# Optimization experiments

Measured on AMD Instinct MI355X. Metric: run time of the kernel, lower is better.

## Reference

```python
import jax, jax.numpy as jnp
from jax import lax
import numpy as np

D_MODEL = 2048
BATCH = 8
SEQ = 2048
DEPTH = 4

GRID_W = 64
CTX_LEN = 256
EPS = 1e-6

CONV_W = 4
CONV_LEFT = 2

LRU_WIDTH = D_MODEL // 2
LRU_BLOCKS = 16
LRU_BLOCK = LRU_WIDTH // LRU_BLOCKS
LRU_C = 8.0

HEAD_DIM = 128
ATT_HEADS = D_MODEL // 256
ATT_KV_HEADS = 2
ATT_GROUP = ATT_HEADS // ATT_KV_HEADS
ATT_WIDTH = ATT_HEADS * HEAD_DIM
KV_WIDTH = ATT_KV_HEADS * HEAD_DIM
WINDOW = 128
ATT_BLOCK = 128
ROPE_THETA = 10000.0

SSD_WIDTH = D_MODEL // 2
SSD_HEAD_DIM = 64
SSD_HEADS = SSD_WIDTH // SSD_HEAD_DIM
SSD_GROUPS = 2
SSD_HPG = SSD_HEADS // SSD_GROUPS
SSD_STATE = 128
SSD_CHUNK = 128
SSD_BC = SSD_GROUPS * SSD_STATE
SSD_CONV_CH = SSD_WIDTH + 2 * SSD_BC

MIX_WIDTH = LRU_WIDTH + ATT_WIDTH + SSD_WIDTH
IN_SIZES = (LRU_WIDTH, LRU_WIDTH, ATT_WIDTH, KV_WIDTH, KV_WIDTH, ATT_WIDTH, SSD_CONV_CH, SSD_WIDTH, SSD_HEADS)
IN_WIDTH = sum(IN_SIZES)


def rmsnorm(x, w):
    xf = x.astype(jnp.float32)
    y = xf * lax.rsqrt(jnp.mean(xf * xf, axis=-1, keepdims=True) + EPS)
    return (y * w.astype(jnp.float32)).astype(x.dtype)


def modulation(cond, ada_w, ada_b):
    m = jax.nn.silu(cond) @ ada_w + ada_b
    return jnp.split(m, 3, axis=-1)


def split_cols(p):
    idx, acc = [], 0
    for s in IN_SIZES[:-1]:
        acc += s
        idx.append(acc)
    return jnp.split(p, idx, axis=-1)


def dwconv_centred(x, w, b):
    ch = x.shape[-1]
    y = lax.conv_general_dilated(x, w[:, None, :], window_strides=(1,),
                                 padding=[(CONV_LEFT, CONV_W - 1 - CONV_LEFT)],
                                 dimension_numbers=('NWC', 'WIO', 'NWC'),
                                 feature_group_count=ch)
    return y + b


def maybe_flip(t, rev):
    return jnp.flip(t, axis=1) if rev else t


def rope_2d(n_lat):
    rows = n_lat // GRID_W
    row = jnp.repeat(jnp.arange(rows), GRID_W).astype(jnp.float32)
    col = jnp.tile(jnp.arange(GRID_W), rows).astype(jnp.float32)
    n_freq = HEAD_DIM // 4
    inv = ROPE_THETA ** (-jnp.arange(n_freq, dtype=jnp.float32) / n_freq)
    ang = jnp.concatenate([row[:, None] * inv, col[:, None] * inv], axis=-1)
    return jnp.cos(ang), jnp.sin(ang)


def apply_rope(x, cos, sin):
    x1, x2 = jnp.split(x, 2, axis=-1)
    c = cos[None, :, None, :].astype(x.dtype)
    s = sin[None, :, None, :].astype(x.dtype)
    return jnp.concatenate([x1 * c - x2 * s, x1 * s + x2 * c], axis=-1)


def linear_scan(a, b, reverse):
    def combine(l, r):
        al, bl = l
        ar, br = r
        return al * ar, ar * bl + br
    _, h = lax.associative_scan(combine, (a, b), axis=1, reverse=reverse)
    return h


def rglru_scan(xc, w_a, b_a, w_x, b_x, lam, h0, reverse):
    bsz, L, W = xc.shape
    xf = xc.astype(jnp.float32)
    xb = xf.reshape(bsz, L, LRU_BLOCKS, LRU_BLOCK)
    r = jax.nn.sigmoid(jnp.einsum('blhi,hij->blhj', xb, w_a.astype(jnp.float32)).reshape(bsz, L, W) + b_a)
    i = jax.nn.sigmoid(jnp.einsum('blhi,hij->blhj', xb, w_x.astype(jnp.float32)).reshape(bsz, L, W) + b_x)
    log_a = -LRU_C * r * jax.nn.softplus(-lam.astype(jnp.float32))
    a = jnp.exp(log_a)
    b = jnp.sqrt(-jnp.expm1(2.0 * log_a)) * (i * xf)
    first = L - 1 if reverse else 0
    b = b.at[:, first].add(a[:, first] * h0)
    h = linear_scan(a, b, reverse)
    h_last = h[:, 0] if reverse else h[:, -1]
    return h, h_last


def rglru_mixer(xc, xl, conv_w, conv_b, ga_w, ga_b, gx_w, gx_b, lam):
    xc = dwconv_centred(xc, conv_w, conv_b)
    xl = dwconv_centred(xl, conv_w, conv_b)
    bsz = xl.shape[0]
    outs_c, outs_l = [], []
    for d, rev in enumerate((False, True)):
        h0 = jnp.zeros((bsz, LRU_WIDTH), jnp.float32)
        h_c, hc_last = rglru_scan(xc, ga_w[d], ga_b[d], gx_w[d], gx_b[d], lam[d], h0, rev)
        h_l, _ = rglru_scan(xl, ga_w[d], ga_b[d], gx_w[d], gx_b[d], lam[d], hc_last, rev)
        outs_c.append(h_c)
        outs_l.append(h_l)
    return (outs_c[0] + outs_c[1]).astype(xc.dtype), (outs_l[0] + outs_l[1]).astype(xl.dtype)


def window_attention(qc, kc, vc, ql, kl, vl, sink):
    bsz, S = ql.shape[:2]
    C = kc.shape[1]
    nb = S // ATT_BLOCK
    scale = HEAD_DIM ** -0.5
    sink_f = sink.astype(jnp.float32).reshape(ATT_KV_HEADS, ATT_GROUP)
    qb = ql.reshape(bsz, nb, ATT_BLOCK, ATT_KV_HEADS, ATT_GROUP, HEAD_DIM)
    pad = ((0, 0), (ATT_BLOCK, ATT_BLOCK), (0, 0), (0, 0))
    kp = jnp.pad(kl, pad).reshape(bsz, nb + 2, ATT_BLOCK, ATT_KV_HEADS, HEAD_DIM)
    vp = jnp.pad(vl, pad).reshape(bsz, nb + 2, ATT_BLOCK, ATT_KV_HEADS, HEAD_DIM)
    kb = jnp.concatenate([kp[:, :-2], kp[:, 1:-1], kp[:, 2:]], axis=2)
    vb = jnp.concatenate([vp[:, :-2], vp[:, 1:-1], vp[:, 2:]], axis=2)
    s_lat = jnp.einsum('bnqkgd,bnjkd->bnkgqj', qb, kb).astype(jnp.float32) * scale
    s_ctx = jnp.einsum('bnqkgd,bckd->bnkgqc', qb, kc).astype(jnp.float32) * scale
    qpos = jnp.arange(nb)[:, None] * ATT_BLOCK + jnp.arange(ATT_BLOCK)[None]
    kpos = jnp.arange(nb)[:, None] * ATT_BLOCK - ATT_BLOCK + jnp.arange(3 * ATT_BLOCK)[None]
    rel = qpos[:, :, None] - kpos[:, None, :]
    valid = (jnp.abs(rel) <= WINDOW) & (kpos[:, None, :] >= 0) & (kpos[:, None, :] < S)
    s_lat = jnp.where(valid[None, :, None, None], s_lat, -jnp.inf)
    sink_l = jnp.broadcast_to(sink_f[None, None, :, :, None, None], s_lat.shape[:-1] + (1,))
    p = jax.nn.softmax(jnp.concatenate([s_lat, s_ctx, sink_l], axis=-1), axis=-1)
    nk = 3 * ATT_BLOCK
    p_lat = p[..., :nk].astype(vl.dtype)
    p_ctx = p[..., nk:nk + C].astype(vl.dtype)
    o_l = jnp.einsum('bnkgqj,bnjkd->bnqkgd', p_lat, vb) + jnp.einsum('bnkgqc,bckd->bnqkgd', p_ctx, vc)
    o_l = o_l.reshape(bsz, S, ATT_WIDTH)
    qcg = qc.reshape(bsz, C, ATT_KV_HEADS, ATT_GROUP, HEAD_DIM)
    s_cc = jnp.einsum('bqkgd,bckd->bkgqc', qcg, kc).astype(jnp.float32) * scale
    sink_c = jnp.broadcast_to(sink_f[None, :, :, None, None], s_cc.shape[:-1] + (1,))
    pc = jax.nn.softmax(jnp.concatenate([s_cc, sink_c], axis=-1), axis=-1)[..., :C].astype(vc.dtype)
    o_c = jnp.einsum('bkgqc,bckd->bqkgd', pc, vc).reshape(bsz, C, ATT_WIDTH)
    return o_c, o_l


def ssd_chunked(x, dt, A, Bm, Cm, h0):
    bsz, L = x.shape[:2]
    Q = SSD_CHUNK
    nc = L // Q
    G, R = SSD_GROUPS, SSD_HPG
    x = x.astype(jnp.float32).reshape(bsz, nc, Q, G, R, SSD_HEAD_DIM)
    dt = dt.reshape(bsz, nc, Q, G, R)
    Bm = Bm.astype(jnp.float32).reshape(bsz, nc, Q, G, SSD_STATE)
    Cm = Cm.astype(jnp.float32).reshape(bsz, nc, Q, G, SSD_STATE)
    Acs = jnp.cumsum(dt * A.reshape(G, R), axis=2)
    A_last = Acs[:, :, -1]
    seg = Acs[:, :, :, None] - Acs[:, :, None, :]
    tril = jnp.tril(jnp.ones((Q, Q), bool))[:, :, None, None]
    decay = jnp.exp(jnp.where(tril, seg, -jnp.inf))
    CB = jnp.einsum('bcign,bcjgn->bcijg', Cm, Bm)
    Wm = CB[..., None] * decay * dt[:, :, None]
    y_diag = jnp.einsum('bcijgr,bcjgrp->bcigrp', Wm, x)
    w_state = jnp.exp(A_last[:, :, None] - Acs) * dt
    states = jnp.einsum('bcjgn,bcjgrp->bcgrpn', Bm, x * w_state[..., None])
    def step(h, inp):
        dec, st = inp
        return jnp.exp(dec)[..., None, None] * h + st, h
    h_final, h_in = lax.scan(step, h0, (jnp.moveaxis(A_last, 1, 0), jnp.moveaxis(states, 1, 0)))
    h_in = jnp.moveaxis(h_in, 0, 1)
    y_off = jnp.einsum('bcign,bcgrpn->bcigrp', Cm, h_in) * jnp.exp(Acs)[..., None]
    y = (y_diag + y_off).reshape(bsz, L, SSD_HEADS, SSD_HEAD_DIM)
    return y, h_final


def ssd_prep(xbc, conv_w, conv_b):
    xbc = jax.nn.silu(dwconv_centred(xbc, conv_w, conv_b))
    xs, Bm, Cm = jnp.split(xbc, [SSD_WIDTH, SSD_WIDTH + SSD_BC], axis=-1)
    bsz, L = xs.shape[:2]
    return (xs.reshape(bsz, L, SSD_HEADS, SSD_HEAD_DIM),
            Bm.reshape(bsz, L, SSD_GROUPS, SSD_STATE),
            Cm.reshape(bsz, L, SSD_GROUPS, SSD_STATE))


def ssd_mixer(xbc_c, z_c, dt_c, xbc_l, z_l, dt_l, conv_w, conv_b, dt_bias, A_log, D_skip, norm_w):
    xc, Bc, Cc = ssd_prep(xbc_c, conv_w, conv_b)
    xl, Bl, Cl = ssd_prep(xbc_l, conv_w, conv_b)
    bsz = xl.shape[0]
    Df = D_skip.astype(jnp.float32)[:, None]
    y_c = Df * xc.astype(jnp.float32)
    y_l = Df * xl.astype(jnp.float32)
    for d, rev in enumerate((False, True)):
        A = -jnp.exp(A_log[d].astype(jnp.float32))
        dtc = jax.nn.softplus(dt_c.astype(jnp.float32) + dt_bias[d])
        dtl = jax.nn.softplus(dt_l.astype(jnp.float32) + dt_bias[d])
        h0 = jnp.zeros((bsz, SSD_GROUPS, SSD_HPG, SSD_HEAD_DIM, SSD_STATE), jnp.float32)
        yc_d, hc = ssd_chunked(maybe_flip(xc, rev), maybe_flip(dtc, rev), A,
                               maybe_flip(Bc, rev), maybe_flip(Cc, rev), h0)
        yl_d, _ = ssd_chunked(maybe_flip(xl, rev), maybe_flip(dtl, rev), A,
                              maybe_flip(Bl, rev), maybe_flip(Cl, rev), hc)
        y_c = y_c + maybe_flip(yc_d, rev)
        y_l = y_l + maybe_flip(yl_d, rev)
    y_c = y_c.reshape(bsz, -1, SSD_WIDTH).astype(xbc_c.dtype)
    y_l = y_l.reshape(bsz, -1, SSD_WIDTH).astype(xbc_l.dtype)
    return rmsnorm(y_c * jax.nn.silu(z_c), norm_w), rmsnorm(y_l * jax.nn.silu(z_l), norm_w)

# ... rest of the reference not shown
```

## Files before the change

kernel.hip:

```cpp
#include <hip/hip_runtime.h>
#include <hip/hip_cooperative_groups.h>
#include <cstdio>
#include <cstdint>
namespace cg = cooperative_groups;
#define DUP_X1A 0
#define DUP_X1B 0
#define DUP_ATT 0
#define DUP_X3A 0
#define DUP_X3B 0
#define DUP_G1 0
#define DUP_P0 0
#define DUP_NORM 0
#define DUP_SYNC 0
#define DUP_E1 0
#define DUP_SWEEP1 0
#define DUP_G2 0
#define DUP_QK 0
#define E1SEL 0
#define DUP_SWEEP 0
#define DUP_STATES 0
#define DUP_FINAL 0
#define AMODE 0
#define FMODE 0
#define DUP_X1Q 0
#define DUP_ATTQ 0
#define DUP_X3Q 0

__device__ __forceinline__ int tidx() { int t = (int)threadIdx.x; asm volatile("" : "+v"(t)); return t; }

namespace pg8 {
#define PG8_LAS __attribute__((address_space(3)))
typedef unsigned short bf16_t;
typedef short bf16x8 __attribute__((ext_vector_type(8)));
typedef float f32x4 __attribute__((ext_vector_type(4)));
typedef unsigned u32x4 __attribute__((ext_vector_type(4)));
constexpr int BM = 256, BK = 64, HALF = 128, HTB = HALF * BK * 2  , STAGE_BYTES = 8 * HTB, NXCD = 8, WGM = 8;

__host__ __device__ __forceinline__ int lds_byte(int r, int c) { const int st = (r >> 4) * 2 + (c >> 5), rr = r & 15, cc = c & 31, ob = rr * 64 + cc * 2; return st * 1024 + (ob ^ (((ob >> 9) & 1) << 5)); }
__host__ __device__ __forceinline__ void stage_rc(int b, int& R, int& C) { const int st = b / 1024, sb = b % 1024, swz = sb ^ (((sb >> 9) & 1) << 5); R = (st >> 1) * 16 + swz / 64; C = (st & 1) * 32 + (swz % 64) / 2; }
__host__ __device__ __forceinline__ int perm32(int rho) { const int n = rho >> 4, i = rho & 15; return 8 * (i >> 2) + 4 * n + (i & 3); }

struct Unit { int pm, pn; };
struct Gemm { const bf16_t* A; const bf16_t* Bt; int M, N, K; };

struct Order {
    int nM, nN, nwg, G, c, skipctx;
    __device__ void init(int nM_, int nN_, int G_, int c_, int skip_) { nM = nM_; nN = nN_; nwg = nM * nN; G = G_; c = c_; skipctx = skip_; }
    __device__ bool next(int i, Unit& u) const {
        const long L = (long)i * G + c; if (L >= nwg) return false;
        int wgid = (int)L; { const int q = nwg / NXCD, r = nwg % NXCD, xcd = wgid % NXCD, off = wgid / NXCD; wgid = (xcd < r ? xcd * (q + 1) : r * (q + 1) + (xcd - r) * q) + off; }
        const int nig = WGM * nN, gid = wgid / nig, fm = gid * WGM, gsz = (nM - fm) < WGM ? (nM - fm) : WGM;
        int pm = fm + ((wgid % nig) % gsz); u.pn = (wgid % nig) / gsz;
        if (skipctx) pm = (pm >> 3) * 9 + 1 + (pm & 7);
        u.pm = pm; return true;
    }
    __device__ __forceinline__ void a_ready(const Unit&) const {}
    __device__ __forceinline__ void done(const Unit&) const {}
};
typedef __bf16 bf16x2_t __attribute__((ext_vector_type(2)));
typedef float f32x2_t __attribute__((ext_vector_type(2)));
__device__ __forceinline__ unsigned cvt_pk_bf16(float lo, float hi) { f32x2_t v = {lo, hi}; bf16x2_t b = __builtin_convertvector(v, bf16x2_t); return __builtin_bit_cast(unsigned, b); }

template <class Epi, class Sched>
__device__ __forceinline__ void gemm_phase(PG8_LAS unsigned char* lds, const Gemm g, const Sched& S, const Epi& E) {
    const int tid = tidx(), wid = __builtin_amdgcn_readfirstlane(tid >> 6), lane = tid & 63, wr = wid >> 2, wc = wid & 3, fr = lane & 15, fq = lane >> 4;
    const int K = g.K, nt = K / BK;
    unsigned voffA[2], voffB[2];
#pragma unroll
    for (int i = 0; i < 2; ++i) { int R, C; stage_rc(tid * 16 + i * 8192, R, C); const int Rb = Epi::PERM ? ((R & ~31) + perm32(R & 31)) : R;
        voffA[i] = (unsigned)(R * K + C) * 2u; voffB[i] = (unsigned)(Rb * K + C) * 2u; }
    const size_t kstep = (size_t)(BK * 2);
    const size_t hstep = (size_t)HALF * K * 2;
    const size_t tstep = 2 * hstep;
    const unsigned ldsw = (unsigned)wid * 1024u;
    const int aoff = lds_byte(wr * 64 + fr, fq * 8), boff = lds_byte(wc * 32 + fr, fq * 8);
#define PG8_SA(b, h) (((b) * 2 + (h)) * HTB)
#define PG8_SB(b, h) ((4 + (b) * 2 + (h)) * HTB)
#define PG8_STAGE(bufoff, gbase, voff) do { _Pragma("unroll") for (int _i = 0; _i < 2; ++_i) \
        __builtin_amdgcn_global_load_lds((const unsigned*)((const char*)(gbase) + (voff)[_i]), (PG8_LAS unsigned*)(lds + (bufoff) + ldsw + _i * 8192), 16, 0, 0); } while (0)
#define PG8_LDA(dst, b, h) do { _Pragma("unroll") for (int m = 0; m < 4; ++m) _Pragma("unroll") for (int k = 0; k < 2; ++k) dst[m][k] = *(const PG8_LAS bf16x8*)(lds + PG8_SA(b, h) + aoff + m * 2048 + k * 1024); } while (0)
#define PG8_LDB(dst, b, h) do { _Pragma("unroll") for (int n = 0; n < 2; ++n) _Pragma("unroll") for (int k = 0; k < 2; ++k) dst[n][k] = *(const PG8_LAS bf16x8*)(lds + PG8_SB(b, h) + boff + n * 2048 + k * 1024); } while (0)
#define PG8_MMA(ai, bj, At, Bt) do { __builtin_amdgcn_s_setprio(1); _Pragma("unroll") for (int m = 0; m < 4; ++m) _Pragma("unroll") for (int n = 0; n < 2; ++n) _Pragma("unroll") for (int k = 0; k < 2; ++k) \
        acc[ai][bj][m][n] = __builtin_amdgcn_mfma_f32_16x16x32_bf16(Bt[n][k], At[m][k], acc[ai][bj][m][n], 0, 0, 0); __builtin_amdgcn_s_setprio(0); } while (0)
#define PG8_WAIT_V(n) asm volatile("s_waitcnt vmcnt(" #n ")" ::: "memory")
#define PG8_WAIT_L(n) asm volatile("s_waitcnt lgkmcnt(" #n ")" ::: "memory")
#define PG8_BAR __builtin_amdgcn_s_barrier()
#define PG8_SCHED __builtin_amdgcn_sched_barrier(0)
    Unit cur, nxt; int ui = 0;
    if (!S.next(0, cur)) return;
    f32x4 acc[2][2][4][2];
#pragma unroll
    for (int a = 0; a < 2; ++a)
#pragma unroll
        for (int b = 0; b < 2; ++b)
#pragma unroll
            for (int m = 0; m < 4; ++m)
#pragma unroll
                for (int n = 0; n < 2; ++n) acc[a][b][m][n] = (f32x4){0.f, 0.f, 0.f, 0.f};
    bf16x8 At[4][2], B0[2][2], B1[2][2];
    const char* cA = (const char*)g.A + (size_t)cur.pm * tstep; const char* cB = (const char*)g.Bt + (size_t)cur.pn * tstep;
    S.a_ready(cur);
    PG8_STAGE(PG8_SB(0, 0), cB, voffB); PG8_STAGE(PG8_SA(0, 0), cA, voffA); PG8_STAGE(PG8_SB(0, 1), cB + hstep, voffB); PG8_STAGE(PG8_SA(0, 1), cA + hstep, voffA);
    if (wr == 1) PG8_BAR;
    PG8_WAIT_V(4); PG8_BAR;
    PG8_STAGE(PG8_SB(1, 0), cB + kstep, voffB); PG8_STAGE(PG8_SA(1, 0), cA + kstep, voffA); PG8_STAGE(PG8_SB(1, 1), cB + hstep + kstep, voffB);
    PG8_WAIT_V(6); PG8_BAR;
    for (;;) {
        const bool has_next = S.next(ui + 1, nxt);
        const char* nA = has_next ? (const char*)g.A + (size_t)nxt.pm * tstep : cA; const char* nB = has_next ? (const char*)g.Bt + (size_t)nxt.pn * tstep : cB;
        for (int t = 0; t < nt; t += 2) {
            const bool last = (t == nt - 2);
            const char* a1 = cA + (size_t)(t + 1) * kstep;
            const char* a2 = last ? nA : cA + (size_t)(t + 2) * kstep; const char* b2 = last ? nB : cB + (size_t)(t + 2) * kstep;
            const char* a3 = a2 + kstep; const char* b3 = b2 + kstep;
            if (last && has_next) S.a_ready(nxt);
            PG8_LDB(B0, 0, 0); PG8_SCHED; PG8_LDA(At, 0, 0); PG8_STAGE(PG8_SA(1, 1), a1 + hstep, voffA);
            PG8_WAIT_L(8); PG8_BAR; PG8_WAIT_L(0); PG8_MMA(0, 0, At, B0); PG8_BAR; PG8_SCHED;
            PG8_LDB(B1, 0, 1); PG8_STAGE(PG8_SB(0, 0), b2, voffB);
            PG8_BAR; PG8_WAIT_L(0); PG8_MMA(0, 1, At, B1); PG8_BAR;
            PG8_LDA(At, 0, 1); PG8_STAGE(PG8_SA(0, 0), a2, voffA);
            PG8_BAR; PG8_WAIT_L(0); PG8_MMA(1, 0, At, B0); PG8_BAR; PG8_SCHED;
            PG8_STAGE(PG8_SB(0, 1), b2 + hstep, voffB);
            PG8_WAIT_V(6); PG8_BAR; PG8_MMA(1, 1, At, B1); PG8_BAR;
            PG8_LDB(B0, 1, 0); PG8_SCHED; PG8_LDA(At, 1, 0); PG8_STAGE(PG8_SA(0, 1), a2 + hstep, voffA);
            PG8_WAIT_L(8); PG8_BAR; PG8_WAIT_L(0); PG8_MMA(0, 0, At, B0); PG8_BAR; PG8_SCHED;
            PG8_LDB(B1, 1, 1); PG8_STAGE(PG8_SB(1, 0), b3, voffB);
            PG8_BAR; PG8_WAIT_L(0); PG8_MMA(0, 1, At, B1); PG8_BAR;
            PG8_LDA(At, 1, 1); PG8_STAGE(PG8_SA(1, 0), a3, voffA);
            PG8_BAR; PG8_WAIT_L(0); PG8_MMA(1, 0, At, B0); PG8_BAR; PG8_SCHED;
            PG8_STAGE(PG8_SB(1, 1), b3 + hstep, voffB);
            PG8_WAIT_V(6); PG8_BAR; PG8_MMA(1, 1, At, B1); PG8_BAR;
        }
        if constexpr (!Epi::AFTER_DRAIN) { E(acc, cur, wr, wc, fr, fq); S.done(cur); }
        if (!has_next) break;
#pragma unroll
        for (int a = 0; a < 2; ++a)
#pragma unroll
            for (int b = 0; b < 2; ++b)
#pragma unroll
                for (int m = 0; m < 4; ++m)
#pragma unroll
                    for (int n = 0; n < 2; ++n) acc[a][b][m][n] = (f32x4){0.f, 0.f, 0.f, 0.f};
        cur = nxt; cA = nA; cB = nB; ++ui;
    }
    PG8_WAIT_V(0);
    if (wr == 0) PG8_BAR;
    PG8_BAR;
    if constexpr (Epi::AFTER_DRAIN) { E.fused(acc, cur, wr, wc, fr, fq, lds, wid, lane); S.done(cur); }
#undef PG8_SA
#undef PG8_SB
#undef PG8_STAGE
#undef PG8_LDA
#undef PG8_LDB
#undef PG8_MMA
#undef PG8_WAIT_V
#undef PG8_WAIT_L
#undef PG8_BAR
#undef PG8_SCHED
}
}

using pg8::bf16_t; using pg8::bf16x8; using pg8::f32x4; using pg8::cvt_pk_bf16;
typedef float f32x16 __attribute__((ext_vector_type(16)));
typedef float f32x8 __attribute__((ext_vector_type(8)));
typedef unsigned u32x2 __attribute__((ext_vector_type(2)));
typedef unsigned u32x4 __attribute__((ext_vector_type(4)));

constexpr int DM = 2048, TPB = 2304, NTOK = 18432, LDP = 7424, MIXW = 3072, NCH = 18;
constexpr int C_LX = 0, C_LG = 1024, C_Q = 2048, C_K = 3072, C_V = 3328, C_AG = 3584, C_XBC = 4608, C_Z = 6144, C_DT = 7168;
constexpr size_t SZ_WTIN = (size_t)4 * 7424 * 2048 * 2, SZ_WTOUT = (size_t)4 * 2048 * 3072 * 2, SZ_MOD = (size_t)4 * 9 * 6144 * 4, SZ_U = (size_t)NTOK * 2048 * 2,
                 SZ_P = (size_t)NTOK * LDP * 2, SZ_MIX = (size_t)NTOK * MIXW * 2, SZ_XB = (size_t)NTOK * 2048 * 4, SZ_ST = (size_t)8 * 2 * 18 * 16 * 8192 * 2,
                 SZ_AL = (size_t)8 * 2 * 18 * 16 * 4, SZ_SUM = (size_t)8 * 2 * 18 * 1024 * 4;
constexpr size_t OFF_WTIN = 0, OFF_WTOUT = OFF_WTIN + SZ_WTIN, OFF_MOD = OFF_WTOUT + SZ_WTOUT, OFF_U = OFF_MOD + SZ_MOD, OFF_P = OFF_U + SZ_U, OFF_MIX = OFF_P + SZ_P,
                 OFF_XB = OFF_MIX + SZ_MIX, OFF_ST = OFF_XB + SZ_XB, OFF_AL = OFF_ST + SZ_ST, OFF_SUMA = OFF_AL + SZ_AL, OFF_SUMB = OFF_SUMA + SZ_SUM, OFF_BAR = OFF_SUMB + SZ_SUM, OFF_SBC = OFF_BAR + 32768, OFF_SBT = OFF_SBC + (size_t)NTOK * 512 * 2, OFF_DTA = OFF_SBT + (size_t)8 * 18 * 2 * 16384 * 2,
                 OFF_ACS = OFF_DTA + (size_t)NTOK * 32 * 4, OFF_HINL = OFF_ACS + (size_t)NTOK * 32 * 4, OFF_GW = OFF_HINL + SZ_SUM, OFF_DTP = OFF_GW + (size_t)4 * 16 * 16384 * 2, OFF_VT = OFF_DTP + (size_t)NTOK * 16 * 4, WS_END = OFF_VT + (size_t)8 * 18 * 2 * 16384 * 2;
constexpr size_t OFF_LXC = OFF_U, OFF_SXT = OFF_U + (size_t)NTOK * 1024 * 2;
constexpr int LDS_CTL = 147456;
constexpr int LDS_BYTES = LDS_CTL + 16;

struct Params {
    const float *x, *c, *ctx, *c_ctx, *norm_w, *ada_w, *ada_b, *w_in, *lru_conv_w, *lru_conv_b, *lru_ga_w, *lru_ga_b, *lru_gx_w, *lru_gx_b, *lru_lambda,
        *att_q_norm, *att_k_norm, *att_sink, *ssd_conv_w, *ssd_conv_b, *ssd_dt_bias, *ssd_A_log, *ssd_D, *ssd_norm_w, *w_out;
    float* out;
    unsigned char* ws;
};
#define WS_WTIN(p) ((bf16_t*)((p).ws + OFF_WTIN))
#define WS_WTOUT(p) ((bf16_t*)((p).ws + OFF_WTOUT))
#define WS_MOD(p) ((float*)((p).ws + OFF_MOD))
#define WS_U(p) ((bf16_t*)((p).ws + OFF_U))
#define WS_P(p) ((bf16_t*)((p).ws + OFF_P))
#define WS_MIX(p) ((bf16_t*)((p).ws + OFF_MIX))
#define WS_XB(p) ((float*)((p).ws + OFF_XB))
// ... 90 lines not shown

__device__ __forceinline__ void transpose_item(const float* W, int K, int N, int nblk, bf16_t* WT, float* scr, int item, int lane) {
    const int kb = item / nblk, nb = item % nblk, k0 = 64 * kb, n0 = 32 * nb;
    const int c4 = lane & 7, r8 = lane >> 3, n = n0 + c4 * 4;
    f32x4 tv[8];
#pragma unroll
    for (int i = 0; i < 8; ++i) tv[i] = (n < N) ? *(const f32x4*)(W + (size_t)(k0 + i * 8 + r8) * N + n) : (f32x4){0.f, 0.f, 0.f, 0.f};
#pragma unroll
    for (int i = 0; i < 8; ++i) { float* d = scr + (i * 8 + r8) * 33 + c4 * 4; d[0] = tv[i].x; d[1] = tv[i].y; d[2] = tv[i].z; d[3] = tv[i].w; }
    asm volatile("s_waitcnt lgkmcnt(0)" ::: "memory");
    const int c = lane & 7;
#pragma unroll
    for (int j = 0; j < 4; ++j) {
        const int nn = (lane >> 3) + 8 * j; const float* s = scr + (8 * c) * 33 + nn;
        u32x4 o; o.x = cvt_pk_bf16(s[0 * 33], s[1 * 33]); o.y = cvt_pk_bf16(s[2 * 33], s[3 * 33]); o.z = cvt_pk_bf16(s[4 * 33], s[5 * 33]); o.w = cvt_pk_bf16(s[6 * 33], s[7 * 33]);
        *(u32x4*)(WT + (size_t)(n0 + nn) * K + k0 + 8 * c) = o;
    }
    asm volatile("s_waitcnt lgkmcnt(0)" ::: "memory");
}

__device__ __forceinline__ void phase0(const Params& p, unsigned char* shm, int G) {
    const int tid = tidx(), lane = tid & 63, wave = tid >> 6;
    float* sf = (float*)shm;
    float* MOD = WS_MOD(p);
    for (int item = blockIdx.x; item < 96; item += G) {
        const int l = item / 24, cgp = item % 24;
        __syncthreads();
        for (int idx = tid; idx < 9 * 2048; idx += 512) { const int r = idx >> 11, k = idx & 2047; const float v = r < 8 ? p.c[r * 2048 + k] : p.c_ctx[k]; sf[idx] = siluf(v); }
        __syncthreads();
        f32x4 acc[9];
#pragma unroll
        for (int r = 0; r < 9; ++r) acc[r] = (f32x4){0.f, 0.f, 0.f, 0.f};
        const float* wp = p.ada_w + ((size_t)l * 2048 + wave * 256) * 6144 + cgp * 256 + lane * 4;
#pragma unroll 16
        for (int kk = 0; kk < 256; ++kk) {
            const f32x4 wv = *(const f32x4*)(wp + (size_t)kk * 6144);
            const int k = wave * 256 + kk;
#pragma unroll
            for (int r = 0; r < 9; ++r) { const float s = sf[r * 2048 + k]; acc[r] += wv * s; }
        }
        __syncthreads();
#pragma unroll
        for (int r = 0; r < 9; ++r) *(f32x4*)(sf + (wave * 9 + r) * 256 + lane * 4) = acc[r];
        __syncthreads();
        for (int idx = tid; idx < 9 * 256; idx += 512) {
            const int r = idx >> 8, col = idx & 255; float s = p.ada_b[l * 6144 + cgp * 256 + col];
#pragma unroll
            for (int w = 0; w < 8; ++w) s += sf[(w * 9 + r) * 256 + col];
            MOD[(size_t)(l * 9 + r) * 6144 + cgp * 256 + col] = s;
        }
    }
    __syncthreads();
    float* scr = sf + wave * (64 * 33);
    const int gw = blockIdx.x * 8 + wave, NGW = G * 8;
    constexpr int I_IN = 32 * 232, I_OUT = 48 * 64;
    for (int it = gw; it < 4 * (I_IN + I_OUT); it += NGW) {
        if (it < 4 * I_IN) { const int l = it / I_IN, r = it % I_IN; transpose_item(p.w_in + (size_t)l * 2048 * 7184, 2048, 7184, 232, WS_WTIN(p) + (size_t)l * 7424 * 2048, scr, r, lane); }
        else { const int it2 = it - 4 * I_IN, l = it2 / I_OUT, r = it2 % I_OUT; transpose_item(p.w_out + (size_t)l * 3072 * 2048, 3072, 2048, 64, WS_WTOUT(p) + (size_t)l * 2048 * 3072, scr, r, lane); }
    }
    for (int idx = (int)blockIdx.x * 512 + tid; idx < 4 * 16 * 16384; idx += G * 512) {
        const int i = idx & 63, o = (idx >> 6) & 63, gate = (idx >> 12) & 1, d = (idx >> 13) & 1, j = (idx >> 14) & 15, l = idx >> 18;
        const float* w = gate ? p.lru_gx_w : p.lru_ga_w;
        WS_GW(p)[idx] = f2bf(w[(size_t)((l * 2 + d) * 16 + j) * 4096 + i * 64 + o]);
    }
}

__device__ __forceinline__ const float* xrow_src(const Params& p, int l, int row) {
    const int b = row / TPB, t = row % TPB;
    if (l == 0) return t < 256 ? p.ctx + ((size_t)b * 256 + t) * DM : p.x + ((size_t)b * 2048 + (t - 256)) * DM;
    return WS_XB(p) + (size_t)row * DM;
}
__device__ __forceinline__ void norm_phase(const Params& p, int l, int G) {
    const int lane = tidx() & 63, wave = tidx() >> 6;
    bf16_t* U = WS_U(p);
    const int gw = (int)blockIdx.x * 8 + wave, NW = G * 8;
    constexpr int R = 2;
#pragma unroll 1
    for (int base = gw; base < NTOK; base += NW * R) {
        f32x4 v[R][8];
#pragma unroll
        for (int u = 0; u < R; ++u) {
            const int row = base + u * NW;
            if (row < NTOK) {
                const float* src = xrow_src(p, l, row);
#pragma unroll
                for (int j = 0; j < 8; ++j) v[u][j] = *(const f32x4*)(src + 4 * lane + 256 * j);
            }
        }
#pragma unroll
        for (int u = 0; u < R; ++u) {
            const int row = base + u * NW;
            if (row < NTOK) {
                const int b = row / TPB, t = row % TPB;
                const float* md = WS_MOD(p) + (size_t)(l * 9 + (t < 256 ? 8 : b)) * 6144;
                float ss = 0.f;
#pragma unroll
                for (int j = 0; j < 8; ++j) ss += v[u][j].x * v[u][j].x + v[u][j].y * v[u][j].y + v[u][j].z * v[u][j].z + v[u][j].w * v[u][j].w;
                ss = wave_sum(ss);
                const float rstd = rsqrtf(ss * (1.f / 2048.f) + 1e-6f);
#pragma unroll
                for (int j = 0; j < 8; ++j) {
                    const int col = 4 * lane + 256 * j;
                    const f32x4 nw = *(const f32x4*)(p.norm_w + l * 2048 + col), sh = *(const f32x4*)(md + col), sc = *(const f32x4*)(md + 2048 + col);
                    const f32x4 y = v[u][j] * rstd * nw * (sc + 1.f) + sh;
                    u32x2 w; w.x = cvt_pk_bf16(y.x, y.y); w.y = cvt_pk_bf16(y.z, y.w);
                    *(u32x2*)(U + (size_t)row * DM + col) = w;
                }
            }
        }
    }
}

struct EpiG1 {
    static constexpr bool PERM = true, AFTER_DRAIN = false;
    bf16_t* P;
    __device__ __forceinline__ void operator()(const f32x4 (&acc)[2][2][4][2], const pg8::Unit& u, int wr, int wc, int fr, int fq) const {
        const int row0 = u.pm * 256 + wr * 64 + fr, col0 = u.pn * 256 + wc * 32 + 8 * fq;
#pragma unroll
        for (int ai = 0; ai < 2; ++ai)
#pragma unroll
            for (int m = 0; m < 4; ++m) { bf16_t* rowp = P + (size_t)(row0 + ai * 128 + m * 16) * LDP + col0;
#pragma unroll
                for (int bj = 0; bj < 2; ++bj) { const f32x4 v0 = acc[ai][bj][m][0], v1 = acc[ai][bj][m][1];
                    u32x4 w; w.x = cvt_pk_bf16(v0.x, v0.y); w.y = cvt_pk_bf16(v0.z, v0.w); w.z = cvt_pk_bf16(v1.x, v1.y); w.w = cvt_pk_bf16(v1.z, v1.w);
                    *(u32x4*)(rowp + bj * 128) = w; } }
    }
};
struct EpiG2 {
    static constexpr bool PERM = true, AFTER_DRAIN = false;
    Params p; int l; int scr;
    __device__ __forceinline__ void operator()(const f32x4 (&acc)[2][2][4][2], const pg8::Unit& u, int wr, int wc, int fr, int fq) const {
        const int row0 = u.pm * 256 + wr * 64 + fr, col0 = u.pn * 256 + wc * 32 + 8 * fq;
#pragma unroll
        for (int ai = 0; ai < 2; ++ai)
#pragma unroll
            for (int m = 0; m < 4; ++m) {
                const int row = row0 + ai * 128 + m * 16, b = row / TPB, t = row % TPB;
                if (l == 3 && t < 256) continue;
                const float* xo = xrow_src(p, l, row);
                float* dst = scr ? (float*)WS_P(p) + (size_t)row * DM : (l == 3) ? p.out + ((size_t)b * 2048 + (t - 256)) * DM : WS_XB(p) + (size_t)row * DM;
                const float* gt = WS_MOD(p) + (size_t)(l * 9 + (t < 256 ? 8 : b)) * 6144 + 4096;
                f32x4 xv[4], gv[4];
#pragma unroll
                for (int q = 0; q < 4; ++q) { const int col = col0 + (q >> 1) * 128 + (q & 1) * 4; xv[q] = *(const f32x4*)(xo + col); gv[q] = *(const f32x4*)(gt + col); }
#pragma unroll
                for (int q = 0; q < 4; ++q) { const int col = col0 + (q >> 1) * 128 + (q & 1) * 4; *(f32x4*)(dst + col) = xv[q] + gv[q] * acc[ai][q >> 1][m][q & 1]; }
            }
    }
};

template <int SCR>
__device__ __forceinline__ void qkprep_row(const Params& p, int l, int row, int lane) {
    const int t = row % TPB;
    bf16_t* rp = WS_P(p) + (size_t)row * LDP;
    float cs = 1.f, sn = 0.f;
    if (t >= 256) {
        const int s = t - 256, rr = s >> 6, cc = s & 63, f = lane & 31;
        const float inv = exp2f(-(float)f * (13.287712379549449f / 32.f));
        const float ang = (float)(lane < 32 ? rr : cc) * inv;
        cs = __cosf(ang); sn = __sinf(ang);
    }
    bf16_t r1[10], r2[10];
#pragma unroll
    for (int slot = 0; slot < 10; ++slot) { const int col = slot < 8 ? C_Q + slot * 128 : C_K + (slot - 8) * 128; r1[slot] = rp[col + lane]; r2[slot] = rp[col + 64 + lane]; }
#pragma unroll
    for (int slot = 0; slot < 10; ++slot) {
        const int col = slot < 8 ? C_Q + slot * 128 : C_K + (slot - 8) * 128;
        const float* w = slot < 8 ? p.att_q_norm + l * 128 : p.att_k_norm + l * 128;
        const float v1 = bf2f(r1[slot]), v2 = bf2f(r2[slot]);
        const float ss = wave_sum(v1 * v1 + v2 * v2);
        const float rstd = rsqrtf(ss * (1.f / 128.f) + 1e-6f);
        const float y1 = v1 * rstd * w[lane], y2 = v2 * rstd * w[64 + lane];
        float o1 = y1 * cs - y2 * sn, o2 = y1 * sn + y2 * cs;
        if (slot < 8) { o1 *= 0.08838834764831845f; o2 *= 0.08838834764831845f; }
        if (SCR) { bf16_t* sp = WS_ST(p) + (size_t)row * 1280 + slot * 128; sp[lane] = f2bf(o1); sp[64 + lane] = f2bf(o2); } else { rp[col + lane] = f2bf(o1); rp[col + 64 + lane] = f2bf(o2); }
    }
}

template <int D, int SCR = 0>
__device__ __forceinline__ void lru_sweep_item(const Params& p, int l, int item, unsigned char* shm) {
    const int tid = tidx(), lane = tid & 63, wave = tid >> 6, ch = tid & 63, seg = tid >> 6;
    const int j = item & 15, b = item >> 4;
    bf16_t* sX = (bf16_t*)shm; bf16_t* sW = (bf16_t*)(shm + 18432);
    float* sA = (float*)(shm + 36864); float* sB = (float*)(shm + 69632); float* sSA = (float*)(shm + 102400); float* sSB = (float*)(shm + 104448);
    bf16_t* sOut = (bf16_t*)(shm + 106496);
    const int mi = wave & 3, nj = wave >> 2, cl = nj * 32 + (lane & 31), cgl = j * 64 + cl;
    const float ba = p.lru_ga_b[(l * 2 + D) * 1024 + cgl], bx = p.lru_gx_b[(l * 2 + D) * 1024 + cgl], sp = softplusf(-p.lru_lambda[(l * 2 + D) * 1024 + cgl]);
    lds_barrier();
    {
        u32x4 wr2[2];
#pragma unroll
        for (int k = 0; k < 2; ++k) { const int idx = tid + k * 512; wr2[k] = *(const u32x4*)(WS_GW(p) + (size_t)(l * 16 + j) * 16384 + D * 8192 + idx * 8); }
#pragma unroll
        for (int k = 0; k < 2; ++k) { const int idx = tid + k * 512; *(u32x4*)(sW + (idx >> 3) * 72 + (idx & 7) * 8) = wr2[k]; }
    }
    u32x4 xr[2], lgr[2], hfr[2];
    {
        const size_t tok0 = (size_t)b * TPB + chunk_at(D, 0) * 128;
#pragma unroll
        for (int k = 0; k < 2; ++k) {
            const int idx = tid + k * 512;
            xr[k] = *(const u32x4*)(WS_LXC(p) + (tok0 + (idx >> 3)) * 1024 + j * 64 + (idx & 7) * 8);
            if (D == 1) { lgr[k] = *(const u32x4*)(WS_P(p) + (tok0 + (idx >> 3)) * LDP + C_LG + j * 64 + (idx & 7) * 8); hfr[k] = *(const u32x4*)(WS_MIX(p) + (tok0 + (idx >> 3)) * MIXW + j * 64 + (idx & 7) * 8); }
        }
    }
    float carry = 0.f;
#pragma unroll 1
    for (int pos = 0; pos < NCH; ++pos) {
        const size_t tok0 = (size_t)b * TPB + chunk_at(D, pos) * 128;
#pragma unroll
        for (int k = 0; k < 2; ++k) { const int idx = tid + k * 512; *(u32x4*)(sX + (idx >> 3) * 72 + (idx & 7) * 8) = xr[k]; }
        u32x4 lgc[2], hfc[2];
        if (D == 1) { lgc[0] = lgr[0]; lgc[1] = lgr[1]; hfc[0] = hfr[0]; hfc[1] = hfr[1]; }
        if (pos + 1 < NCH) {
            const size_t tokn = (size_t)b * TPB + chunk_at(D, pos + 1) * 128;
#pragma unroll
            for (int k = 0; k < 2; ++k) {
                const int idx = tid + k * 512;
                xr[k] = *(const u32x4*)(WS_LXC(p) + (tokn + (idx >> 3)) * 1024 + j * 64 + (idx & 7) * 8);
                if (D == 1) { lgr[k] = *(const u32x4*)(WS_P(p) + (tokn + (idx >> 3)) * LDP + C_LG + j * 64 + (idx & 7) * 8); hfr[k] = *(const u32x4*)(WS_MIX(p) + (tokn + (idx >> 3)) * MIXW + j * 64 + (idx & 7) * 8); }
            }
        }
        lds_barrier();
        {
            f32x16 ga, gx;
#pragma unroll
            for (int r = 0; r < 16; ++r) { ga[r] = 0.f; gx[r] = 0.f; }
            mm32<64>(ga, sX + mi * 32 * 72, 72, sW + (nj * 32) * 72, 72, lane);
            mm32<64>(gx, sX + mi * 32 * 72, 72, sW + (64 + nj * 32) * 72, 72, lane);
#pragma unroll
// ... 548 lines not shown
#define XB_SPIN_CAP (1u << 18)
#define LAS __attribute__((address_space(3)))
__device__ __forceinline__ unsigned xb_ld(unsigned* p)              { return __hip_atomic_load(p, __ATOMIC_RELAXED, __HIP_MEMORY_SCOPE_AGENT); }
__device__ __forceinline__ unsigned xb_add(unsigned* p, unsigned v) { return __hip_atomic_fetch_add(p, v, __ATOMIC_RELAXED, __HIP_MEMORY_SCOPE_AGENT); }
__device__ __forceinline__ unsigned xb_xcc_id() { return (unsigned)__builtin_amdgcn_s_getreg((3 << 11) | 20) & 0xFu; }
#define XB_SPIN(cond, bar) do { unsigned _sp = 0; while (cond) { __builtin_amdgcn_s_sleep(1); \
    if ((++_sp & 255u) == 0u) { if (xb_ld(&(bar)[XB_TMO])) break; if (_sp > XB_SPIN_CAP) { atomicAdd(&(bar)[XB_TMO], 1u); break; } } } } while (0)
struct XcdBarrier { unsigned* bar; unsigned x; volatile LAS unsigned* st; };
__device__ __forceinline__ XcdBarrier xcd_barrier_post(unsigned* bar, volatile LAS unsigned* st) {
    XcdBarrier b; b.bar = bar; b.x = xb_xcc_id(); b.st = st;
    if (tidx() == 0) (void)xb_add(&bar[XB_XCNT(b.x)], 1u);
    return b;
}
__device__ __forceinline__ void xcd_barrier_complete(unsigned* bar, unsigned x, unsigned& nloc, unsigned& nx) {
    const unsigned G = gridDim.x * gridDim.y * gridDim.z;
    unsigned sum, cnt, mine, sp = 0u;
    for (;;) {
        sum = 0u; cnt = 0u; mine = 0u;
#pragma unroll
        for (unsigned j = 0; j < 16; ++j) { const unsigned c = xb_ld(&bar[XB_XCNT(j)]); sum += c; cnt += (c > 0u) ? 1u : 0u; mine = (j == x) ? c : mine; }
        if (sum == G) break;
        __builtin_amdgcn_s_sleep(1);
        if ((++sp & 255u) == 0u) { if (xb_ld(&bar[XB_TMO])) break; if (sp > XB_SPIN_CAP) { atomicAdd(&bar[XB_TMO], 1u); break; } }
    }
    nloc = mine > 0u ? mine : 1u; nx = cnt > 0u ? cnt : 1u;
}
__device__ __forceinline__ void xcd_barrier(const XcdBarrier& b) {
    asm volatile("s_waitcnt vmcnt(0)" ::: "memory");
    __syncthreads();
    if (tidx() == 0) {
        unsigned* bar = b.bar;
        __builtin_amdgcn_s_waitcnt(0);
        unsigned nloc = b.st[0], nx = b.st[1];
        if (nloc == 0u) { xcd_barrier_complete(bar, b.x, nloc, nx); b.st[0] = nloc; b.st[1] = nx; }
        const unsigned old = xb_add(&bar[XB_XSUB(b.x)], 1u);
        const unsigned gen = old / nloc;
        if (old + 1u == (gen + 1u) * nloc) {
            __builtin_amdgcn_fence(__ATOMIC_RELEASE, "agent");
            asm volatile("s_waitcnt vmcnt(0)" ::: "memory");
            const unsigned og = xb_add(&bar[XB_TOP], 1u);
            const unsigned tg = og / nx;
            if (og + 1u == (tg + 1u) * nx) xb_add(&bar[XB_TOPGEN], 1u);
            else XB_SPIN(xb_ld(&bar[XB_TOPGEN]) == tg, bar);
            __builtin_amdgcn_fence(__ATOMIC_ACQUIRE, "agent");
            xb_add(&bar[XB_XGEN(b.x)], 1u);
            asm volatile("s_waitcnt vmcnt(0)" ::: "memory");
        } else {
            XB_SPIN(xb_ld(&bar[XB_XGEN(b.x)]) == gen, bar);
            __builtin_amdgcn_fence(__ATOMIC_ACQUIRE, "agent");
            asm volatile("s_waitcnt vmcnt(0)" ::: "memory");
        }
    }
    __syncthreads();
}


#define QUEUE_LOOP(ctr, NITEMS, BODY) do { \
    volatile LAS unsigned* _mb = (volatile LAS unsigned*)(shm + LDS_CTL + 8); \
    int it = bid; \
    while (it < (NITEMS)) { \
        unsigned _nx = 0u; if (tidx() == 0) _nx = xb_add((ctr), 1u) + (unsigned)G; \
        BODY; \
        __syncthreads(); \
        if (tidx() == 0) _mb[0] = _nx; \
        __syncthreads(); \
        it = (int)_mb[0]; \
    } } while (0)

__global__ __launch_bounds__(512) void mega(Params p) {
    extern __shared__ __attribute__((aligned(16))) unsigned char shm[];
    cg::grid_group grid = cg::this_grid();
    const int G = (int)gridDim.x, bid = (int)blockIdx.x;
    if (tidx() < 4) ((volatile LAS unsigned*)(shm + LDS_CTL))[tidx()] = 0u;
    __syncthreads();
    unsigned* qctr = (unsigned*)(p.ws + OFF_BAR) + 3584;
    const XcdBarrier xb = xcd_barrier_post((unsigned*)(p.ws + OFF_BAR), (volatile LAS unsigned*)(shm + LDS_CTL));
    for (int rep = 0; rep < 1 + DUP_P0; ++rep) phase0(p, shm, G);
    grid.sync();
#pragma unroll 1
    for (int l = 0; l < 4; ++l) {
        for (int rep = 0; rep < 1 + DUP_NORM; ++rep) norm_phase(p, l, G);
        xcd_barrier(xb);
        {
            pg8::Gemm g{WS_U(p), WS_WTIN(p) + (size_t)l * 7424 * 2048, NTOK, 7168, 2048};
            pg8::Order S; S.init(72, 28, G, bid, 0);
            EpiG1 E{WS_P(p)};
            for (int rep = 0; rep < 1 + DUP_G1; ++rep) pg8::gemm_phase<EpiG1, pg8::Order>((PG8_LAS unsigned char*)shm, g, S, E);
            {
                const int tq = tidx(), wave = tq >> 6, lane = tq & 63, fr = lane & 15, fq = lane >> 4;
                for (int wu = bid * 8 + wave; wu < NTOK / 16; wu += G * 8) {
                    const bf16_t* ap = WS_U(p) + (size_t)(wu * 16 + fr) * 2048 + 8 * fq;
                    const bf16_t* bp = WS_WTIN(p) + ((size_t)l * 7424 + 7168 + fr) * 2048 + 8 * fq;
                    f32x4 acc = (f32x4){0.f, 0.f, 0.f, 0.f};
#pragma unroll 8
                    for (int kk = 0; kk < 64; ++kk) { const bf16x8 a = *(const bf16x8*)(ap + kk * 32), bq = *(const bf16x8*)(bp + kk * 32); acc = __builtin_amdgcn_mfma_f32_16x16x32_bf16(a, bq, acc, 0, 0, 0); }
#pragma unroll
                    for (int r = 0; r < 4; ++r) WS_DTP(p)[(size_t)(wu * 16 + fq * 4 + r) * 16 + fr] = acc[r];
                }
            }
        }
        for (int rep = 0; rep < 1 + DUP_SYNC; ++rep) xcd_barrier(xb);
        for (int rep = 0; rep < 1 + DUP_E1; ++rep) {
            if (rep == 0 || E1SEL == 0 || E1SEL == 1) for (int it = bid; it < 144; it += G) prep_dt_item(p, l, it);
            if (rep == 0 || E1SEL == 0 || E1SEL == 2) { __syncthreads(); prep_tiles(p, l, bid, G, shm); }
            if (rep == 0 || E1SEL == 0 || E1SEL == 3) prep_elem(p, l, G);
        }
        { const int tq = tidx(), wave = tq >> 6, lane = tq & 63; for (int row = bid * 8 + wave; row < NTOK; row += G * 8) qkprep_row<0>(p, l, row, lane);
#if DUP_QK
          for (int row = bid * 8 + wave; row < NTOK; row += G * 8) qkprep_row<1>(p, l, row, lane);
#endif
        }
        xcd_barrier(xb);
        QUEUE_LOOP(qctr + (l * 3 + 0) * 64, 128 + 576, { if (it < 128) lru_sweep_item<0>(p, l, it, shm); else ssd_states_item(p, l, it - 128, shm); });
#if DUP_X1Q
        __syncthreads(); QUEUE_LOOP(qctr + (12 + l * 3 + 0) * 64, 128 + 576, { if (it < 128) lru_sweep_item<0>(p, l, it, shm); else ssd_states_item(p, l, it - 128, shm); });
#endif
#if DUP_SWEEP
        __syncthreads(); for (int it = bid; it < 128; it += G) lru_sweep_item<0>(p, l, it, shm);
#endif
#if DUP_STATES
        __syncthreads(); for (int it = bid; it < 256; it += G) ssd_states_item(p, l, it, shm);
#endif
        xcd_barrier(xb);
        QUEUE_LOOP(qctr + (l * 3 + 1) * 64, 256 + 576, { if (it < 256) ssd_recur_item(p, it); else attn_item<0>(p, l, it - 256, shm); });
#if DUP_ATTQ
        __syncthreads(); QUEUE_LOOP(qctr + (12 + l * 3 + 1) * 64, 576, { attn_item<AMODE>(p, l, it, shm); });
#endif
        xcd_barrier(xb);
        QUEUE_LOOP(qctr + (l * 3 + 2) * 64, 128 + 576, { if (it < 128) lru_sweep_item<1>(p, l, it, shm); else ssd_final_item<0>(p, l, it - 128, shm); });
#if DUP_FINAL
        __syncthreads(); for (int it = bid; it < 256; it += G) ssd_final_item<FMODE>(p, l, it, shm);
#endif
#if DUP_SWEEP1
        __syncthreads(); for (int it = bid; it < 128; it += G) lru_sweep_item<1, 1>(p, l, it, shm);
#endif
        xcd_barrier(xb);
#ifndef SK_X4
        ssd_norm_phase(p, l, G);
#endif
        xcd_barrier(xb);
        {
            pg8::Gemm g{WS_MIX(p), WS_WTOUT(p) + (size_t)l * 2048 * 3072, NTOK, 2048, 3072};
            pg8::Order S; S.init(l == 3 ? 64 : 72, 8, G, bid, l == 3 ? 1 : 0);
            EpiG2 E{p, l, 0};
#if DUP_G2
            { EpiG2 E2{p, l, 1}; pg8::gemm_phase<EpiG2, pg8::Order>((PG8_LAS unsigned char*)shm, g, S, E2); }
#endif
#ifndef SK_G2
            pg8::gemm_phase<EpiG2, pg8::Order>((PG8_LAS unsigned char*)shm, g, S, E);
#endif
        }
        if (l < 3) xcd_barrier(xb);
    }
}

extern "C" void kernel_launch(void* const* d_in, const int* in_sizes, int n_in, void* d_out, int out_size, void* d_ws, size_t ws_size, hipStream_t stream) {
    static int grid = 0;
    if (grid == 0) {
        if (n_in != 25 || ws_size < WS_END) { fprintf(stderr, "kernel_launch: need 25 inputs and %zu bytes of workspace (got %d, %zu)\n", (size_t)WS_END, n_in, ws_size); grid = -1; return; }
        int dev = 0, cus = 0, per_cu = 0;
        hipGetDevice(&dev);
        hipDeviceGetAttribute(&cus, hipDeviceAttributeMultiprocessorCount, dev);
        if (hipFuncSetAttribute((const void*)mega, hipFuncAttributeMaxDynamicSharedMemorySize, LDS_BYTES) != hipSuccess) { fprintf(stderr, "kernel_launch: hipFuncSetAttribute failed\n"); grid = -1; return; }
        if (hipOccupancyMaxActiveBlocksPerMultiprocessor(&per_cu, (const void*)mega, 512, LDS_BYTES) != hipSuccess || per_cu < 1) { fprintf(stderr, "kernel_launch: occupancy query gave %d\n", per_cu); per_cu = 1; }
        (void)hipGetLastError();
        grid = cus * 1;
        if (grid <= 0) grid = 256;
    }
    if (grid < 0) return;
    Params p{};
    const float** pf = (const float**)&p;
    for (int i = 0; i < 25; ++i) pf[i] = (const float*)d_in[i];
    p.out = (float*)d_out; p.ws = (unsigned char*)d_ws;
    if (hipMemsetAsync((char*)d_ws + OFF_BAR, 0, 32768, stream) != hipSuccess) { fprintf(stderr, "kernel_launch: memset of barrier words failed\n"); return; }
    void* args[] = {&p};
    hipError_t e = hipLaunchCooperativeKernel((const void*)mega, dim3(grid), dim3(512), args, LDS_BYTES, stream);
    if (e != hipSuccess) fprintf(stderr, "cooperative launch failed: %s (grid %d)\n", hipGetErrorString(e), grid);
}
```

Measured before the change: 5.683 ms.

## Split-K the output GEMM tail tiles to balance the last wave

The output projection now runs 64 row tiles through the normal scheduler in layers 0-2. The last 8 row tiles are split four ways along K into 256 units, which write fp32 partial sums into the scratch buffer. The following layer's norm phase reduces the partials and applies the gated residual for those rows. This targets the partial final wave of GEMM tiles across the CUs, at the cost of extra partial-sum memory traffic and a reduction step.

After: 5.627 ms. About the same (-1.0%).

```diff
diff --git a/kernel.hip b/kernel.hip
--- a/kernel.hip
+++ b/kernel.hip
@@ -40,8 +40,8 @@
 __host__ __device__ __forceinline__ void stage_rc(int b, int& R, int& C) { const int st = b / 1024, sb = b % 1024, swz = sb ^ (((sb >> 9) & 1) << 5); R = (st >> 1) * 16 + swz / 64; C = (st & 1) * 32 + (swz % 64) / 2; }
 __host__ __device__ __forceinline__ int perm32(int rho) { const int n = rho >> 4, i = rho & 15; return 8 * (i >> 2) + 4 * n + (i & 3); }
 
-struct Unit { int pm, pn; };
-struct Gemm { const bf16_t* A; const bf16_t* Bt; int M, N, K; };
+struct Unit { int pm, pn, ks; };
+struct Gemm { const bf16_t* A; const bf16_t* Bt; int M, N, K, ld; };
 
 struct Order {
     int nM, nN, nwg, G, c, skipctx;
@@ -52,25 +52,31 @@
         const int nig = WGM * nN, gid = wgid / nig, fm = gid * WGM, gsz = (nM - fm) < WGM ? (nM - fm) : WGM;
         int pm = fm + ((wgid % nig) % gsz); u.pn = (wgid % nig) / gsz;
         if (skipctx) pm = (pm >> 3) * 9 + 1 + (pm & 7);
-        u.pm = pm; return true;
+        u.pm = pm; u.ks = 0; return true;
     }
     __device__ __forceinline__ void a_ready(const Unit&) const {}
     __device__ __forceinline__ void done(const Unit&) const {}
 };
 typedef __bf16 bf16x2_t __attribute__((ext_vector_type(2)));
 typedef float f32x2_t __attribute__((ext_vector_type(2)));
+struct TailOrder {
+    int c, G;
+    __device__ bool next(int i, Unit& u) const { const int L = i * G + c; if (L >= 256) return false; u.pm = 64 + (L >> 5); u.pn = (L >> 2) & 7; u.ks = L & 3; return true; }
+    __device__ __forceinline__ void a_ready(const Unit&) const {}
+    __device__ __forceinline__ void done(const Unit&) const {}
+};
 __device__ __forceinline__ unsigned cvt_pk_bf16(float lo, float hi) { f32x2_t v = {lo, hi}; bf16x2_t b = __builtin_convertvector(v, bf16x2_t); return __builtin_bit_cast(unsigned, b); }
 
 template <class Epi, class Sched>
 __device__ __forceinline__ void gemm_phase(PG8_LAS unsigned char* lds, const Gemm g, const Sched& S, const Epi& E) {
     const int tid = tidx(), wid = __builtin_amdgcn_readfirstlane(tid >> 6), lane = tid & 63, wr = wid >> 2, wc = wid & 3, fr = lane & 15, fq = lane >> 4;
-    const int K = g.K, nt = K / BK;
+    const int K = g.K, LD = g.ld, nt = K / BK;
     unsigned voffA[2], voffB[2];
 #pragma unroll
     for (int i = 0; i < 2; ++i) { int R, C; stage_rc(tid * 16 + i * 8192, R, C); const int Rb = Epi::PERM ? ((R & ~31) + perm32(R & 31)) : R;
-        voffA[i] = (unsigned)(R * K + C) * 2u; voffB[i] = (unsigned)(Rb * K + C) * 2u; }
+        voffA[i] = (unsigned)(R * LD + C) * 2u; voffB[i] = (unsigned)(Rb * LD + C) * 2u; }
     const size_t kstep = (size_t)(BK * 2);
-    const size_t hstep = (size_t)HALF * K * 2;
+    const size_t hstep = (size_t)HALF * LD * 2;
     const size_t tstep = 2 * hstep;
     const unsigned ldsw = (unsigned)wid * 1024u;
     const int aoff = lds_byte(wr * 64 + fr, fq * 8), boff = lds_byte(wc * 32 + fr, fq * 8);
@@ -98,7 +104,7 @@
 #pragma unroll
                 for (int n = 0; n < 2; ++n) acc[a][b][m][n] = (f32x4){0.f, 0.f, 0.f, 0.f};
     bf16x8 At[4][2], B0[2][2], B1[2][2];
-    const char* cA = (const char*)g.A + (size_t)cur.pm * tstep; const char* cB = (const char*)g.Bt + (size_t)cur.pn * tstep;
+    const char* cA = (const char*)g.A + (size_t)cur.pm * tstep + (size_t)cur.ks * K * 2; const char* cB = (const char*)g.Bt + (size_t)cur.pn * tstep + (size_t)cur.ks * K * 2;
     S.a_ready(cur);
     PG8_STAGE(PG8_SB(0, 0), cB, voffB); PG8_STAGE(PG8_SA(0, 0), cA, voffA); PG8_STAGE(PG8_SB(0, 1), cB + hstep, voffB); PG8_STAGE(PG8_SA(0, 1), cA + hstep, voffA);
     if (wr == 1) PG8_BAR;
@@ -107,7 +113,7 @@
     PG8_WAIT_V(6); PG8_BAR;
     for (;;) {
         const bool has_next = S.next(ui + 1, nxt);
-        const char* nA = has_next ? (const char*)g.A + (size_t)nxt.pm * tstep : cA; const char* nB = has_next ? (const char*)g.Bt + (size_t)nxt.pn * tstep : cB;
+        const char* nA = has_next ? (const char*)g.A + (size_t)nxt.pm * tstep + (size_t)nxt.ks * K * 2 : cA; const char* nB = has_next ? (const char*)g.Bt + (size_t)nxt.pn * tstep + (size_t)nxt.ks * K * 2 : cB;
         for (int t = 0; t < nt; t += 2) {
             const bool last = (t == nt - 2);
             const char* a1 = cA + (size_t)(t + 1) * kstep;
@@ -364,9 +370,23 @@
         for (int u = 0; u < R; ++u) {
             const int row = base + u * NW;
             if (row < NTOK) {
+                if (l >= 1 && row >= 16384) {
+                    const float* xo = xrow_src(p, l - 1, row);
+                    const float* gt = WS_MOD(p) + (size_t)((l - 1) * 9 + 7) * 6144 + 4096;
+                    const float* pp = (const float*)WS_P(p) + (size_t)(row - 16384) * 2048;
+                    float* xn = WS_XB(p) + (size_t)row * DM;
+#pragma unroll
+                    for (int j = 0; j < 8; ++j) {
+                        const int col = 4 * lane + 256 * j;
+                        const f32x4 s = (*(const f32x4*)(pp + col) + *(const f32x4*)(pp + (size_t)2048 * 2048 + col)) + (*(const f32x4*)(pp + (size_t)2 * 2048 * 2048 + col) + *(const f32x4*)(pp + (size_t)3 * 2048 * 2048 + col));
+                        v[u][j] = *(const f32x4*)(xo + col) + *(const f32x4*)(gt + col) * s;
+                        *(f32x4*)(xn + col) = v[u][j];
+                    }
+                } else {
                 const float* src = xrow_src(p, l, row);
 #pragma unroll
                 for (int j = 0; j < 8; ++j) v[u][j] = *(const f32x4*)(src + 4 * lane + 256 * j);
+                }
             }
         }
 #pragma unroll
@@ -428,6 +448,21 @@
 #pragma unroll
                 for (int q = 0; q < 4; ++q) { const int col = col0 + (q >> 1) * 128 + (q & 1) * 4; *(f32x4*)(dst + col) = xv[q] + gv[q] * acc[ai][q >> 1][m][q & 1]; }
             }
+    }
+};
+
+struct EpiPart {
+    static constexpr bool PERM = true, AFTER_DRAIN = false;
+    float* part;
+    __device__ __forceinline__ void operator()(const f32x4 (&acc)[2][2][4][2], const pg8::Unit& u, int wr, int wc, int fr, int fq) const {
+        const int row0 = (u.pm - 64) * 256 + wr * 64 + fr, col0 = u.pn * 256 + wc * 32 + 8 * fq;
+        float* base = part + (size_t)u.ks * 2048 * 2048;
+#pragma unroll
+        for (int ai = 0; ai < 2; ++ai)
+#pragma unroll
+            for (int m = 0; m < 4; ++m) { float* rowp = base + (size_t)(row0 + ai * 128 + m * 16) * 2048 + col0;
+#pragma unroll
+                for (int bj = 0; bj < 2; ++bj) { *(f32x4*)(rowp + bj * 128) = acc[ai][bj][m][0]; *(f32x4*)(rowp + bj * 128 + 4) = acc[ai][bj][m][1]; } }
     }
 };
 
@@ -1142,7 +1177,7 @@
         for (int rep = 0; rep < 1 + DUP_NORM; ++rep) norm_phase(p, l, G);
         xcd_barrier(xb);
         {
-            pg8::Gemm g{WS_U(p), WS_WTIN(p) + (size_t)l * 7424 * 2048, NTOK, 7168, 2048};
+            pg8::Gemm g{WS_U(p), WS_WTIN(p) + (size_t)l * 7424 * 2048, NTOK, 7168, 2048, 2048};
             pg8::Order S; S.init(72, 28, G, bid, 0);
             EpiG1 E{WS_P(p)};
             for (int rep = 0; rep < 1 + DUP_G1; ++rep) pg8::gemm_phase<EpiG1, pg8::Order>((PG8_LAS unsigned char*)shm, g, S, E);
@@ -1200,8 +1235,8 @@
 #endif
         xcd_barrier(xb);
         {
-            pg8::Gemm g{WS_MIX(p), WS_WTOUT(p) + (size_t)l * 2048 * 3072, NTOK, 2048, 3072};
-            pg8::Order S; S.init(l == 3 ? 64 : 72, 8, G, bid, l == 3 ? 1 : 0);
+            pg8::Gemm g{WS_MIX(p), WS_WTOUT(p) + (size_t)l * 2048 * 3072, NTOK, 2048, 3072, 3072};
+            pg8::Order S; S.init(64, 8, G, bid, l == 3 ? 1 : 0);
             EpiG2 E{p, l, 0};
 #if DUP_G2
             { EpiG2 E2{p, l, 1}; pg8::gemm_phase<EpiG2, pg8::Order>((PG8_LAS unsigned char*)shm, g, S, E2); }
@@ -1210,7 +1245,13 @@
             pg8::gemm_phase<EpiG2, pg8::Order>((PG8_LAS unsigned char*)shm, g, S, E);
 #endif
         }
-        if (l < 3) xcd_barrier(xb);
+        if (l < 3) {
+            pg8::Gemm gt{WS_MIX(p), WS_WTOUT(p) + (size_t)l * 2048 * 3072, NTOK, 2048, 768, 3072};
+            pg8::TailOrder St{bid, G};
+            EpiPart Et{(float*)WS_P(p)};
+            pg8::gemm_phase<EpiPart, pg8::TailOrder>((PG8_LAS unsigned char*)shm, gt, St, Et);
+            xcd_barrier(xb);
+        }
     }
 }
 
```
